# Performance work log

Measured on AMD Instinct MI355X. Metric: run time of the kernel, lower is better.

## Reference

```python
"""Hybrid bidirectional encoder layer (Hymba-style parallel head groups) applied to two request batches with shared weights.

Inputs:  x_prompt (BATCH, SEQ, D_MODEL), x_sample (DEC_BATCH, DEC_SEQ, D_MODEL), per-layer weights stacked on a leading DEPTH axis.
Outputs: (y_prompt (BATCH, SEQ, D_MODEL), y_sample (DEC_BATCH, DEC_SEQ, D_MODEL)).

Per layer:
  h = RMSNorm(x); one combined input projection -> [q_A | k_A | v_A | q_B | k_B | v_B]
  mixer A: LongNet mixture of dilated sliding-window attentions, (window, dilation) in (128,1),(512,4),(2048,16),
           keys at offsets +-d, +-2d, ... up to window/2 on each side plus self, taken by stride; the three results are
           merged with weights proportional to their softmax denominators. QK-norm, ALiBi on true distance.
  mixer B: banded grouped-query attention, |t-s| <= 128, learned per-head sink logit, QK-norm, ALiBi.
  each mixer output is RMS-normalised, concatenated and passed through one output projection; residual add.
  channel mixer: RMSNorm -> up-projection (gate|value) -> centred depthwise conv (width 3) -> SiLU(gate)*value -> down; residual add.
"""
import jax, jax.numpy as jnp
from jax import lax
import numpy as np

D_MODEL = 1024
BATCH = 1
SEQ = 16384
DEPTH = 1
DEC_BATCH = 16
DEC_SEQ = 2048

HEAD_DIM = 64
N_HEADS_A = 8
N_HEADS_B = 8
N_KV_B = 2
WIDTH_A = N_HEADS_A * HEAD_DIM
WIDTH_B = N_HEADS_B * HEAD_DIM
KV_WIDTH_B = N_KV_B * HEAD_DIM
MIX_WIDTH = WIDTH_A + WIDTH_B
IN_WIDTH = 3 * WIDTH_A + WIDTH_B + 2 * KV_WIDTH_B
DILATED_CONFIGS = ((128, 1), (512, 4), (2048, 16))
WINDOW_B = 128
D_FF = 2816
CONV_WIDTH = 3
EPS = 1e-6
NEG_INF = -1e30


def alibi_slopes():
    n = N_HEADS_A + N_HEADS_B
    h = np.arange(1, n + 1, dtype=np.float32)
    s = np.exp2(-8.0 * h / n).astype(np.float32)
    return jnp.asarray(s[N_HEADS_B:]), jnp.asarray(s[:N_HEADS_B])


def rms_norm(x, g):
    xf = x.astype(jnp.float32)
    y = xf * lax.rsqrt(jnp.mean(xf * xf, axis=-1, keepdims=True) + EPS)
    return (y * g.astype(jnp.float32)).astype(x.dtype)


def banded_attention(q, k, v, key_valid, radius, dist_scale, slopes, sink=None):
    """Bidirectional banded attention with |offset| <= radius, computed in blocks of size radius.
    q: (N, L, G, R, dh); k, v: (N, L, G, dh); key_valid: (N, L) bool; slopes: (G, R);
    dist_scale converts offsets to true token distance for ALiBi; sink: (G, R) or None.
    Returns out (N, L, G, R, dh) float32 and log-denominator lse (N, L, G, R) float32."""
    n, L, G, R, dh = q.shape
    blk = radius
    nb = -(-L // blk)
    pad = nb * blk - L
    q = jnp.pad(q, ((0, 0), (0, pad), (0, 0), (0, 0), (0, 0)))
    kv_pad = ((0, 0), (blk, pad + blk), (0, 0), (0, 0))
    k = jnp.pad(k, kv_pad)
    v = jnp.pad(v, kv_pad)
    valid = jnp.pad(key_valid, ((0, 0), (blk, pad + blk)))

    def windows(a):
        a = a.reshape((n, nb + 2, blk) + a.shape[2:])
        return jnp.concatenate([a[:, :-2], a[:, 1:-1], a[:, 2:]], axis=2)

    kw, vw, mw = windows(k), windows(v), windows(valid)
    qb = q.reshape(n, nb, blk, G, R, dh)
    s = jnp.einsum('nbqgrd,nbkgd->nbgrqk', qb, kw).astype(jnp.float32) * (dh ** -0.5)
    rel = jnp.arange(3 * blk)[None, :] - blk - jnp.arange(blk)[:, None]
    dist = jnp.abs(rel).astype(jnp.float32) * dist_scale
    s = s - slopes.astype(jnp.float32)[:, :, None, None] * dist
    allowed = (jnp.abs(rel) <= radius)[None, None, None, None] & mw[:, :, None, None, None, :]
    s = jnp.where(allowed, s, NEG_INF)
    m = jnp.max(s, axis=-1)
    if sink is not None:
        sk = sink.astype(jnp.float32)[None, None, :, :, None]
        m = jnp.maximum(m, sk)
    p = jnp.exp(s - m[..., None])
    denom = jnp.sum(p, axis=-1)
    if sink is not None:
        denom = denom + jnp.exp(sk - m)
    o = jnp.einsum('nbgrqk,nbkgd->nbqgrd', p.astype(v.dtype), vw).astype(jnp.float32)
    denom_t = jnp.transpose(denom, (0, 1, 4, 2, 3))
    m_t = jnp.transpose(m, (0, 1, 4, 2, 3))
    o = o / denom_t[..., None]
    lse = m_t + jnp.log(denom_t)
    o = o.reshape(n, nb * blk, G, R, dh)[:, :L]
    lse = lse.reshape(n, nb * blk, G, R)[:, :L]
    return o, lse


def dilated_attention(q, k, v, slopes):
    """Mixture of dilated sliding windows. q, k, v: (B, S, H, dh); slopes: (H,). Returns (B, S, H, dh) float32."""
    b, S, H, dh = q.shape
    outs, lses = [], []
    for window, d in DILATED_CONFIGS:
        radius = window // (2 * d)
        Sd = -(-S // d) * d
        pad = ((0, 0), (0, Sd - S), (0, 0), (0, 0))

        def split(a):
            a = a.reshape((b, Sd // d, d) + a.shape[2:])
            a = jnp.swapaxes(a, 1, 2)
            return a.reshape((b * d, Sd // d) + a.shape[3:])

        def merge(a):
            a = a.reshape((b, d, Sd // d) + a.shape[2:])
            a = jnp.swapaxes(a, 1, 2)
            return a.reshape((b, Sd) + a.shape[3:])[:, :S]

        valid = jnp.broadcast_to(jnp.arange(Sd) < S, (b, Sd))
        qs = split(jnp.pad(q, pad))[:, :, :, None]
        ks = split(jnp.pad(k, pad))
        vs = split(jnp.pad(v, pad))
        o, lse = banded_attention(qs, ks, vs, split(valid), radius, float(d), slopes[:, None])
        outs.append(merge(o[:, :, :, 0]))
        lses.append(merge(lse[:, :, :, 0]))
    w = jax.nn.softmax(jnp.stack(lses, axis=0), axis=0)
    return jnp.sum(w[..., None] * jnp.stack(outs, axis=0), axis=0)


def encoder_layer(x, norm1, w_in, q_norm_a, k_norm_a, q_norm_b, k_norm_b, sink_b,
                  out_norm_a, out_norm_b, w_out, norm2, w_up, conv_w, conv_b, w_down):
    b, S, _ = x.shape
    slopes_a, slopes_b = alibi_slopes()
    h = rms_norm(x, norm1)
    proj = h @ w_in
    cuts = [WIDTH_A, 2 * WIDTH_A, 3 * WIDTH_A, 3 * WIDTH_A + WIDTH_B, 3 * WIDTH_A + WIDTH_B + KV_WIDTH_B]
    qa, ka, va, qb, kb, vb = jnp.split(proj, cuts, axis=-1)

    qa = rms_norm(qa.reshape(b, S, N_HEADS_A, HEAD_DIM), q_norm_a)
    ka = rms_norm(ka.reshape(b, S, N_HEADS_A, HEAD_DIM), k_norm_a)
    va = va.reshape(b, S, N_HEADS_A, HEAD_DIM)
    ya = dilated_attention(qa, ka, va, slopes_a).astype(x.dtype).reshape(b, S, WIDTH_A)

    rep = N_HEADS_B // N_KV_B
    qb = rms_norm(qb.reshape(b, S, N_KV_B, rep, HEAD_DIM), q_norm_b)
    kb = rms_norm(kb.reshape(b, S, N_KV_B, HEAD_DIM), k_norm_b)
    vb = vb.reshape(b, S, N_KV_B, HEAD_DIM)
    valid = jnp.ones((b, S), dtype=bool)
    yb, _ = banded_attention(qb, kb, vb, valid, WINDOW_B, 1.0,
                             slopes_b.reshape(N_KV_B, rep), sink_b.reshape(N_KV_B, rep))
    yb = yb.astype(x.dtype).reshape(b, S, WIDTH_B)

    y = jnp.concatenate([rms_norm(ya, out_norm_a), rms_norm(yb, out_norm_b)], axis=-1)
    x = x + y @ w_out

    u = rms_norm(x, norm2) @ w_up
    half = CONV_WIDTH // 2
    up = jnp.pad(u, ((0, 0), (half, half), (0, 0)))
    c = conv_b
    for j in range(CONV_WIDTH):
        c = c + up[:, j:j + S] * conv_w[j]
    gate, val = jnp.split(c, 2, axis=-1)
    return x + (jax.nn.silu(gate) * val) @ w_down


def setup_inputs(seed: int = 0) -> dict:
    key = jax.random.key(seed)
    ks = jax.random.split(key, 20)
    f32 = jnp.float32

    def nrm(k, shape, scale):
        return jax.random.normal(k, shape, f32) * scale

    def gain(k, shape):
        return 1.0 + 0.02 * jax.random.normal(k, shape, f32)

    return {
        'x_prompt': nrm(ks[0], (BATCH, SEQ, D_MODEL), 1.0),
        'x_sample': nrm(ks[1], (DEC_BATCH, DEC_SEQ, D_MODEL), 1.0),
        'norm1': gain(ks[2], (DEPTH, D_MODEL)),
        'w_in': nrm(ks[3], (DEPTH, D_MODEL, IN_WIDTH), D_MODEL ** -0.5),
        'q_norm_a': gain(ks[4], (DEPTH, HEAD_DIM)),
        'k_norm_a': gain(ks[5], (DEPTH, HEAD_DIM)),
        'q_norm_b': gain(ks[6], (DEPTH, HEAD_DIM)),
        'k_norm_b': gain(ks[7], (DEPTH, HEAD_DIM)),
        'sink_b': nrm(ks[8], (DEPTH, N_HEADS_B), 0.1),
        'out_norm_a': gain(ks[9], (DEPTH, WIDTH_A)),
        'out_norm_b': gain(ks[10], (DEPTH, WIDTH_B)),
        'w_out': nrm(ks[11], (DEPTH, MIX_WIDTH, D_MODEL), MIX_WIDTH ** -0.5),
        'norm2': gain(ks[12], (DEPTH, D_MODEL)),
        'w_up': nrm(ks[13], (DEPTH, D_MODEL, 2 * D_FF), D_MODEL ** -0.5),
        'conv_w': nrm(ks[14], (DEPTH, CONV_WIDTH, 2 * D_FF), CONV_WIDTH ** -0.5),
        'conv_b': nrm(ks[15], (DEPTH, 2 * D_FF), 0.02),
        'w_down': nrm(ks[16], (DEPTH, D_FF, D_MODEL), D_FF ** -0.5),
    }


def reference(x_prompt, x_sample, norm1, w_in, q_norm_a, k_norm_a, q_norm_b, k_norm_b, sink_b,
              out_norm_a, out_norm_b, w_out, norm2, w_up, conv_w, conv_b, w_down):
    y_prompt = x_prompt
    y_sample = x_sample
    for l in range(DEPTH):
        layer_args = (norm1[l], w_in[l], q_norm_a[l], k_norm_a[l], q_norm_b[l], k_norm_b[l], sink_b[l],
                      out_norm_a[l], out_norm_b[l], w_out[l], norm2[l], w_up[l], conv_w[l], conv_b[l], w_down[l])
        y_prompt = encoder_layer(y_prompt, *layer_args)
        y_sample = encoder_layer(y_sample, *layer_args)
    return (y_prompt, y_sample)
```

## Files before the change

### kernel.hip

```cpp
#include <hip/hip_runtime.h>
#include <hip/hip_cooperative_groups.h>
#include <cstdio>
#include <cstdint>
namespace cg = cooperative_groups;
namespace pg8 {
#define PG8_LAS __attribute__((address_space(3)))
typedef unsigned short bf16_t;
typedef short bf16x8 __attribute__((ext_vector_type(8)));
typedef float f32x4 __attribute__((ext_vector_type(4)));
typedef unsigned u32x4 __attribute__((ext_vector_type(4)));
constexpr int BM = 256, BK = 64, HALF = 128, HTB = HALF * BK * 2  , STAGE_BYTES = 8 * HTB, NXCD = 8, WGM = 8;

__host__ __device__ __forceinline__ int lds_byte(int r, int c) { const int st = (r >> 4) * 2 + (c >> 5), rr = r & 15, cc = c & 31, ob = rr * 64 + cc * 2; return st * 1024 + (ob ^ (((ob >> 9) & 1) << 5)); }
__host__ __device__ __forceinline__ void stage_rc(int b, int& R, int& C) { const int st = b / 1024, sb = b % 1024, swz = sb ^ (((sb >> 9) & 1) << 5); R = (st >> 1) * 16 + swz / 64; C = (st & 1) * 32 + (swz % 64) / 2; }
__host__ __device__ __forceinline__ int perm32(int rho) { const int n = rho >> 4, i = rho & 15; return 8 * (i >> 2) + 4 * n + (i & 3); }

struct Unit { int pm, pn; };
struct Gemm { const bf16_t* A; const bf16_t* Bt; int M, N, K; int a_tile_rows; };

struct StaticOrder {
    int nM, nN, nwg, G, c;
    __host__ __device__ void init(int M, int N, int G_, int c_) { nM = M / BM; nN = N / BM; nwg = nM * nN; G = G_; c = c_; }
    __host__ __device__ bool next(int i, Unit& u) const {
        const long L = (long)i * G + c; if (L >= nwg) return false;
// ... 69 lines not shown
                if (fq == 0) unsafeAtomicAdd(ssq + gr, s);
                asm volatile("" ::: "memory"); }
    }
};
struct EpiDown {
    static constexpr bool PERM = true, AFTER_DRAIN = false;
    const bf16_t* xb; float* out;
    __device__ __forceinline__ void operator()(f32x4 (&acc)[2][2][4][2], const Unit& u, int wr, int wc, int fr, int fq, int wid, int lane) const {
        const int col0 = u.pn * BM + wc * 32 + 8 * fq;
#pragma unroll
        for (int ai = 0; ai < 2; ++ai)
#pragma unroll
            for (int m = 0; m < 4; ++m) { const int gr = u.pm * BM + ai * HALF + wr * 64 + m * 16 + fr;
                float* o = out + (size_t)gr * DMODEL + col0; const bf16_t* xr = xb + (size_t)gr * DMODEL + col0;
#pragma unroll
                for (int bj = 0; bj < 2; ++bj) { const u32x4 w = *(const u32x4*)(xr + bj * HALF);
                    f32x4 a = {__uint_as_float(w.x << 16), __uint_as_float(w.x & 0xffff0000u), __uint_as_float(w.y << 16), __uint_as_float(w.y & 0xffff0000u)};
                    f32x4 b = {__uint_as_float(w.z << 16), __uint_as_float(w.z & 0xffff0000u), __uint_as_float(w.w << 16), __uint_as_float(w.w & 0xffff0000u)};
                    a += acc[ai][bj][m][0]; b += acc[ai][bj][m][1]; *(f32x4*)(o + bj * HALF) = a; *(f32x4*)(o + bj * HALF + 4) = b; }
                asm volatile("" ::: "memory"); }
    }
};
__device__ __forceinline__ bool seq_first(int gr) { return gr == 0 || (gr >= MPROMPT && (gr & 2047) == 0); }
__device__ __forceinline__ bool seq_last(int gr) { return gr >= MPROMPT - 1 && (gr & 2047) == 2047; }
struct EpiUp {
    static constexpr bool PERM = true, AFTER_DRAIN = false;
    bf16_t* H; const float* ssq; const float* cw; const float* cb; PG8_LAS float* xch;
    __device__ __forceinline__ void operator()(f32x4 (&acc)[2][2][4][2], const Unit& u, int wr, int wc, int fr, int fq, int wid, int lane) const {
        const int lr0 = wr * 64 + fr, gr0 = 254 * u.pm - 1 + lr0;
#pragma unroll
        for (int ai = 0; ai < 2; ++ai)
#pragma unroll
            for (int m = 0; m < 4; ++m) { int gr = gr0 + ai * HALF + m * 16; gr = gr < 0 ? 0 : (gr > MTOK - 1 ? MTOK - 1 : gr);
                const float rs = __builtin_amdgcn_rsqf(ssq[gr] * (1.0f / DMODEL) + 1e-6f);
#pragma unroll
                for (int bj = 0; bj < 2; ++bj)
#pragma unroll
                    for (int n = 0; n < 2; ++n) acc[ai][bj][m][n] *= rs; }
#pragma unroll
        for (int ai = 0; ai < 2; ++ai) {
            if (fr == 0) { PG8_LAS float* p = xch + ((wid * 2 + ai) * 2 + 0) * 64 + 8 * fq;
#pragma unroll
                for (int bj = 0; bj < 2; ++bj)
#pragma unroll
                    for (int n = 0; n < 2; ++n) *(PG8_LAS f32x4*)(p + bj * 32 + 4 * n) = acc[ai][bj][0][n]; }
            if (fr == 15) { PG8_LAS float* p = xch + ((wid * 2 + ai) * 2 + 1) * 64 + 8 * fq;
#pragma unroll
                for (int bj = 0; bj < 2; ++bj)
#pragma unroll
                    for (int n = 0; n < 2; ++n) *(PG8_LAS f32x4*)(p + bj * 32 + 4 * n) = acc[ai][bj][3][n]; }
        }
        asm volatile("s_waitcnt lgkmcnt(0)" ::: "memory"); __builtin_amdgcn_s_barrier(); asm volatile("" ::: "memory");
        const int ow = (1 - wr) * 4 + wc;
        const int srcP = ((lane & 48) | ((fr + 15) & 15)) * 4, srcN = ((lane & 48) | ((fr + 1) & 15)) * 4;
        const int ch0 = 128 * u.pn + 32 * wc + 8 * fq;
#pragma unroll
        for (int n = 0; n < 2; ++n) {
            f32x4 w0[2], w1[2], w2[2], bb[2];
#pragma unroll
            for (int bj = 0; bj < 2; ++bj) { const int ch = ch0 + 4 * n + bj * DFF_;
                w0[bj] = *(const f32x4*)(cw + ch); w1[bj] = *(const f32x4*)(cw + 2 * DFF_ + ch); w2[bj] = *(const f32x4*)(cw + 4 * DFF_ + ch); bb[bj] = *(const f32x4*)(cb + ch); }
#pragma unroll
            for (int ai = 0; ai < 2; ++ai) {
                const int aiT = wr == 1 ? ai : ai - 1, aiB = wr == 0 ? ai : ai + 1;
#pragma unroll
                for (int m = 0; m < 4; ++m) {
                    const int lr = lr0 + ai * HALF + m * 16, gr = gr0 + ai * HALF + m * 16;
                    const bool first = seq_first(gr), last = seq_last(gr);
                    f32x4 c[2];
#pragma unroll
                    for (int bj = 0; bj < 2; ++bj) {
                        const f32x4 cur = acc[ai][bj][m][n];
                        f32x4 pv, nx;
#pragma unroll
                        for (int e = 0; e < 4; ++e) {
                            const float sP = (m > 0 && fr == 15) ? acc[ai][bj][m > 0 ? m - 1 : 0][n][e] : cur[e];
                            const float sN = (m < 3 && fr == 0) ? acc[ai][bj][m < 3 ? m + 1 : 3][n][e] : cur[e];
                            pv[e] = __builtin_bit_cast(float, __builtin_amdgcn_ds_bpermute(srcP, __builtin_bit_cast(int, sP)));
                            nx[e] = __builtin_bit_cast(float, __builtin_amdgcn_ds_bpermute(srcN, __builtin_bit_cast(int, sN))); }
                        if (m == 0) { const f32x4 top = (aiT >= 0) ? *(const PG8_LAS f32x4*)(xch + ((ow * 2 + (aiT < 0 ? 0 : aiT)) * 2 + 1) * 64 + 8 * fq + bj * 32 + 4 * n) : (f32x4){0.f, 0.f, 0.f, 0.f}; if (fr == 0) pv = top; }
                        if (m == 3) { const f32x4 bot = (aiB <= 1) ? *(const PG8_LAS f32x4*)(xch + ((ow * 2 + (aiB > 1 ? 1 : aiB)) * 2 + 0) * 64 + 8 * fq + bj * 32 + 4 * n) : (f32x4){0.f, 0.f, 0.f, 0.f}; if (fr == 15) nx = bot; }
                        if (first) pv = (f32x4){0.f, 0.f, 0.f, 0.f};
                        if (last) nx = (f32x4){0.f, 0.f, 0.f, 0.f};
                        c[bj] = bb[bj] + w0[bj] * pv + w1[bj] * cur + w2[bj] * nx;
                    }
                    f32x4 hv;
#pragma unroll
                    for (int e = 0; e < 4; ++e) { const float g = c[0][e]; hv[e] = g * __builtin_amdgcn_rcpf(1.0f + __builtin_amdgcn_exp2f(-1.4426950408889634f * g)) * c[1][e]; }
                    f32x2 pk; pk.x = __builtin_bit_cast(float, cvtpk(hv[0], hv[1])); pk.y = __builtin_bit_cast(float, cvtpk(hv[2], hv[3]));
                    if (lr >= 1 && lr <= 254 && gr < MTOK) *(f32x2*)(H + (size_t)gr * DFF_ + ch0 + 4 * n) = pk;
                    asm volatile("" ::: "memory");
                }
            }
        }
    }
};
template <class Epi, class Sched, bool ALIGN_EPI = false, bool SP2 = false>
__device__ __forceinline__ void gemm_phase(PG8_LAS unsigned char* lds, const Gemm g, const Sched& S, const Epi& E) {
    int tid_ = threadIdx.x; asm volatile("" : "+v"(tid_));
    const int tid = tid_, wid = __builtin_amdgcn_readfirstlane(tid >> 6), lane = tid & 63, wr = wid >> 2, wc = wid & 3, fr = lane & 15, fq = lane >> 4;
    const int K = g.K, nt = K / BK;
    unsigned voffA[2], voffB[2];
#pragma unroll
    for (int i = 0; i < 2; ++i) { int R, C; stage_rc(tid * 16 + i * 8192, R, C); const int Rb = Epi::PERM ? ((R & ~31) + perm32(R & 31)) : R;
        voffA[i] = (unsigned)(R * K + C) * 2u; voffB[i] = (unsigned)(Rb * K + C) * 2u; }
    const size_t kstep = (size_t)(BK * 2);
    const size_t hstep = (size_t)HALF * K * 2;
    const size_t tstep = 2 * hstep; const size_t tstepA = (size_t)g.a_tile_rows * K * 2;
    const unsigned ldsw = (unsigned)wid * 1024u;
    const int aoff = lds_byte(wr * 64 + fr, fq * 8), boff = lds_byte(wc * 32 + fr, fq * 8);
#define PG8_SA(b, h) (((b) * 2 + (h)) * HTB)
#define PG8_SB(b, h) ((4 + (b) * 2 + (h)) * HTB)
#define PG8_STAGE(bufoff, gbase, voff) do { _Pragma("unroll") for (int _i = 0; _i < 2; ++_i) \
        __builtin_amdgcn_global_load_lds((const unsigned*)((const char*)(gbase) + (voff)[_i]), (PG8_LAS unsigned*)(lds + (bufoff) + ldsw + _i * 8192), 16, 0, 0); } while (0)
#define PG8_LDA(dst, b, h) do { _Pragma("unroll") for (int m = 0; m < 4; ++m) _Pragma("unroll") for (int k = 0; k < 2; ++k) dst[m][k] = *(const PG8_LAS bf16x8*)(lds + PG8_SA(b, h) + aoff + m * 2048 + k * 1024); } while (0)
#define PG8_LDB(dst, b, h) do { _Pragma("unroll") for (int n = 0; n < 2; ++n) _Pragma("unroll") for (int k = 0; k < 2; ++k) dst[n][k] = *(const PG8_LAS bf16x8*)(lds + PG8_SB(b, h) + boff + n * 2048 + k * 1024); } while (0)
#define PG8_MMA(ai, bj, At, Bt) do { __builtin_amdgcn_s_setprio(1); _Pragma("unroll") for (int m = 0; m < 4; ++m) _Pragma("unroll") for (int n = 0; n < 2; ++n) _Pragma("unroll") for (int k = 0; k < 2; ++k) \
        acc[ai][bj][m][n] = __builtin_amdgcn_mfma_f32_16x16x32_bf16(Bt[n][k], At[m][k], acc[ai][bj][m][n], 0, 0, 0); __builtin_amdgcn_s_setprio(0); } while (0)
#define PG8_WAIT_V(n) asm volatile("s_waitcnt vmcnt(" #n ")" ::: "memory")
#define PG8_WAIT_L(n) asm volatile("s_waitcnt lgkmcnt(" #n ")" ::: "memory")
#define PG8_BAR __builtin_amdgcn_s_barrier()
#define PG8_SCHED __builtin_amdgcn_sched_barrier(0)
    Unit cur, nxt; int ui = 0;
    if (!S.next(0, cur)) return;
    f32x4 acc[2][2][4][2];
#pragma unroll
    for (int a = 0; a < 2; ++a)
#pragma unroll
        for (int b = 0; b < 2; ++b)
#pragma unroll
            for (int m = 0; m < 4; ++m)
#pragma unroll
// ... 225 lines not shown
#pragma unroll
    for (int j = 0; j < 4; ++j) { const f32x4 gg = gr[64 * j]; o8[64 * j] = (unsigned long long)cvtpk(v[j].x * rstd * gg.x, v[j].y * rstd * gg.y) | ((unsigned long long)cvtpk(v[j].z * rstd * gg.z, v[j].w * rstd * gg.w) << 32); }
}

__device__ __forceinline__ void rms_rows4_to_bf16(const float* xrow, const float* g, bf16* orow, int lane) {
    f32x4 v[4][4]; float s[4];
#pragma unroll
    for (int k = 0; k < 4; ++k)
#pragma unroll
        for (int j = 0; j < 4; ++j) v[k][j] = ((const f32x4*)(xrow + (size_t)k * DM) + lane)[64 * j];
    f32x4 gg[4];
#pragma unroll
    for (int j = 0; j < 4; ++j) gg[j] = ((const f32x4*)g + lane)[64 * j];
#pragma unroll
    for (int k = 0; k < 4; ++k) { s[k] = 0.f;
#pragma unroll
        for (int j = 0; j < 4; ++j) s[k] += (v[k][j].x * v[k][j].x + v[k][j].y * v[k][j].y) + (v[k][j].z * v[k][j].z + v[k][j].w * v[k][j].w); }
#pragma unroll
    for (int o = 1; o < 64; o <<= 1) {
#pragma unroll
        for (int k = 0; k < 4; ++k) s[k] += __shfl_xor(s[k], o); }
#pragma unroll
    for (int k = 0; k < 4; ++k) { const float rstd = __builtin_amdgcn_rsqf(s[k] * (1.f / DM) + EPS);
        unsigned long long* o8 = (unsigned long long*)(orow + (size_t)k * DM) + lane;
#pragma unroll
        for (int j = 0; j < 4; ++j) o8[64 * j] = (unsigned long long)cvtpk(v[k][j].x * rstd * gg[j].x, v[k][j].y * rstd * gg[j].y) | ((unsigned long long)cvtpk(v[k][j].z * rstd * gg[j].z, v[k][j].w * rstd * gg[j].w) << 32); }
}

template <int NKEYS, int NTHR>
__device__ __forceinline__ void stage_load(v4u (&kr)[NKEYS * 8 / NTHR], v4u (&vr)[NKEYS * 8 / NTHR], const bf16* proj, int kcol, int vcol, int tok0, int dshift, int kidx0, int Ls, int t) {
    constexpr int NIT = NKEYS * 8 / NTHR;
    const int c = t & 7;
#pragma unroll
    for (int it = 0; it < NIT; ++it) { const int rho = (it * NTHR + t) >> 3, kidx = kidx0 + rho; const bool ok = (unsigned)kidx < (unsigned)Ls;
        const bf16* rowp = proj + (size_t)(tok0 + ((ok ? kidx : 0) << dshift)) * INW + 8 * c;
        kr[it] = *(const v4u*)(rowp + kcol); vr[it] = *(const v4u*)(rowp + vcol); }
}
template <int NKEYS, int NTHR>
__device__ __forceinline__ void stage_write(const v4u (&kr)[NKEYS * 8 / NTHR], const v4u (&vr)[NKEYS * 8 / NTHR], LAS unsigned char* Kl, LAS unsigned char* Vl, int t) {
    constexpr int NIT = NKEYS * 8 / NTHR;
    const int c = t & 7;
#pragma unroll
    for (int it = 0; it < NIT; ++it) { const int rho = (it * NTHR + t) >> 3;
        *(LAS v4u*)(Kl + rho * 128 + 16 * (c ^ ((rho >> 1) & 7))) = kr[it];
        *(LAS v4u*)(Vl + (c >> 2) * (NKEYS * 64) + rho * 64 + (c & 3) * 16) = vr[it]; }
}
__device__ __forceinline__ void load_q_raw(v4u (&raw)[4], const bf16* qrow, int lane) {
#pragma unroll
    for (int d0 = 0; d0 < 4; ++d0) raw[d0] = *(const v4u*)(qrow + 16 * d0 + 8 * (lane >> 5));
}
typedef short v4i16_t __attribute__((ext_vector_type(4)));
__device__ __forceinline__ s16x4 vtr(const LAS unsigned char* p) { return __builtin_bit_cast(s16x4, __builtin_amdgcn_ds_read_tr16_b64_v4i16((LAS v4i16_t*)p)); }
template <int R, bool BAND, bool EDGE, bool SAFE>
__device__ __forceinline__ void attn_tile(const bf16x8 (&kf)[4], const LAS unsigned char* vq0, int vhs, int j, int kidx_t0, int Ls, const bf16x8 (&qf)[4], float base, float nslope, float negM, f32x16 (&o)[2], float& l, int hi) {
    f32x16 s = {0.f, 0.f, 0.f, 0.f, 0.f, 0.f, 0.f, 0.f, 0.f, 0.f, 0.f, 0.f, 0.f, 0.f, 0.f, 0.f};
#pragma unroll
    for (int d0 = 0; d0 < 4; ++d0) s = __builtin_amdgcn_mfma_f32_32x32x16_bf16(kf[d0], qf[d0], s, 0, 0, 0);
    if (SAFE) {
#pragma unroll
        for (int r = 0; r < 16; ++r) s[r] += negM; }
    const float basej = base + (float)(32 * j);
    float pr[16];
#pragma unroll
    for (int r = 0; r < 16; ++r) { const float relf = basej + (float)((r & 3) + 8 * (r >> 2));
        float p = __builtin_amdgcn_exp2f(__builtin_fmaf(__builtin_fabsf(relf), nslope, s[r]));
        if (BAND) p = (__builtin_fabsf(relf) <= (float)R) ? p : 0.f;
        if (EDGE) { const int kidx = kidx_t0 + 32 * j + (r & 3) + 8 * (r >> 2) + 4 * hi; p = ((unsigned)kidx < (unsigned)Ls) ? p : 0.f; }
        l += p; pr[r] = p; }
    v4u w0, w1; w0.x = cvtpk(pr[0], pr[1]); w0.y = cvtpk(pr[2], pr[3]); w0.z = cvtpk(pr[4], pr[5]); w0.w = cvtpk(pr[6], pr[7]);
    w1.x = cvtpk(pr[8], pr[9]); w1.y = cvtpk(pr[10], pr[11]); w1.z = cvtpk(pr[12], pr[13]); w1.w = cvtpk(pr[14], pr[15]);
    const bf16x8 pa0 = __builtin_bit_cast(bf16x8, w0), pa1 = __builtin_bit_cast(bf16x8, w1);
    const LAS unsigned char* vq = vq0 + j * 2048;
#pragma unroll
    for (int dh = 0; dh < 2; ++dh)
#pragma unroll
        for (int s2 = 0; s2 < 2; ++s2) { const s16x4 lo = vtr(vq + dh * vhs + s2 * 1024), h4 = vtr(vq + dh * vhs + s2 * 1024 + 512);
            const bf16x8 vf = (bf16x8){lo[0], lo[1], lo[2], lo[3], h4[0], h4[1], h4[2], h4[3]};
            o[dh] = __builtin_amdgcn_mfma_f32_32x32x16_bf16(s2 ? pa1 : pa0, vf, o[dh], 0, 0, 0); }
}
template <int NT, int R, bool EDGE, bool SAFE>
__device__ __forceinline__ void attn_task(const LAS unsigned char* Kl, const LAS unsigned char* Vl, int vhs, int row0, int kidx_t0, int Ls, const bf16x8 (&qf)[4], float slope2, float negM, f32x16 (&o)[2], float& l, int lane) {
    const int q = lane & 31, hi = lane >> 5;
    const LAS unsigned char* vp = Vl + row0 * 64 + (4 * hi + ((lane & 15) >> 2)) * 64 + (16 * ((lane >> 4) & 1) + 4 * (lane & 3)) * 2;
    const int sw = (q >> 1) & 7;
    const LAS unsigned char* kp0 = Kl + (row0 + q) * 128 + 16 * ((0 + hi) ^ sw); const LAS unsigned char* kp1 = Kl + (row0 + q) * 128 + 16 * ((2 + hi) ^ sw);
    const LAS unsigned char* kp2 = Kl + (row0 + q) * 128 + 16 * ((4 + hi) ^ sw); const LAS unsigned char* kp3 = Kl + (row0 + q) * 128 + 16 * ((6 + hi) ^ sw);
    float base = (float)(4 * hi - R - q); asm volatile("" : "+v"(base));
    const float nslope = -slope2;
#define LOADK(dst, jj) do { dst[0] = *(const LAS bf16x8*)(kp0 + (jj) * 4096); dst[1] = *(const LAS bf16x8*)(kp1 + (jj) * 4096); dst[2] = *(const LAS bf16x8*)(kp2 + (jj) * 4096); dst[3] = *(const LAS bf16x8*)(kp3 + (jj) * 4096); } while (0)
    bf16x8 kf[4];
    LOADK(kf, 0);
    attn_tile<R, true, EDGE, SAFE>(kf, vp, vhs, 0, kidx_t0, Ls, qf, base, nslope, negM, o, l, hi);
#pragma unroll 1
    for (int j = 1; j < NT - 1; ++j) {
        LOADK(kf, j);
        attn_tile<R, false, EDGE, SAFE>(kf, vp, vhs, j, kidx_t0, Ls, qf, base, nslope, negM, o, l, hi);
    }
    LOADK(kf, NT - 1);
    attn_tile<R, true, EDGE, SAFE>(kf, vp, vhs, NT - 1, kidx_t0, Ls, qf, base, nslope, negM, o, l, hi);
#undef LOADK
}
__device__ __forceinline__ void store_partial(const f32x16 (&o)[2], float l, bf16* OB, float* LB, int tokq0, int dshift, int h, int lane) {
    const int hi = lane >> 5, d = lane & 31;
    l += __shfl_xor(l, 32);
    if (hi == 0) LB[(size_t)(tokq0 + (d << dshift)) * 8 + h] = l;
#pragma unroll
    for (int r = 0; r < 16; ++r) { const int qq = (r & 3) + 8 * (r >> 2) + 4 * hi; bf16* p = OB + (size_t)(tokq0 + (qq << dshift)) * 512 + h * 64 + d;
        p[0] = (bf16)(cvtpk(o[0][r], 0.f) & 0xffffu); p[32] = (bf16)(cvtpk(o[1][r], 0.f) & 0xffffu); }
}
struct AUnit { int tok0, dshift, Ls, cc, h, c; };
__device__ __forceinline__ AUnit decode_a(int su) {
    AUnit a; const int sidx = su / 48, k = su % 48, blk = sidx >> 3; a.h = sidx & 7; a.c = 2 - (k >> 4); a.dshift = 2 * a.c; const int kk = k & 15;
    int seq0, S, bis; if (blk < 8) { seq0 = 0; S = 16384; bis = blk; } else { seq0 = MP + 2048 * (blk - 8); S = 2048; bis = 0; }
    a.Ls = S >> a.dshift; const int cpb = 16 >> a.dshift  , res = kk / cpb; a.cc = bis * cpb + kk % cpb; a.tok0 = seq0 + res; return a;
}
struct BUnit { int seq0, S, lcb, g2; };
__device__ __forceinline__ BUnit decode_b(int u) {
    BUnit b; b.g2 = u / 768; const int cb = u % 768;
    if (cb < 256) { b.seq0 = 0; b.S = 16384; b.lcb = cb; } else { b.seq0 = MP + 2048 * ((cb - 256) >> 5); b.S = 2048; b.lcb = (cb - 256) & 31; } return b;
}

#define LDS_BAR() asm volatile("s_waitcnt lgkmcnt(0)\n\ts_barrier" ::: "memory")
#define xp (args.in[0])
#define xs (args.in[1])
#define norm1 (args.in[2])
#define w_in (args.in[3])
#define qna (args.in[4])
#define kna (args.in[5])
#define qnb (args.in[6])
#define knb (args.in[7])
#define sinkb (args.in[8])
#define ona (args.in[9])
#define onb (args.in[10])
#define w_out (args.in[11])
#define norm2 (args.in[12])
#define w_up (args.in[13])
#define conv_w (args.in[14])
#define conv_b (args.in[15])
#define w_down (args.in[16])
#define out (args.dout)
#define SSQ ((float*)(args.ws + WS_SSQ))
#define WIN ((bf16*)(args.ws + WS_WIN))
#define WOUT ((bf16*)(args.ws + WS_WOUT))
#define WUP ((bf16*)(args.ws + WS_WUP))
#define WDN ((bf16*)(args.ws + WS_WDN))
#define XN ((bf16*)(args.ws + WS_XN) + DM)
#define PROJ ((bf16*)(args.ws + WS_PROJ))
#define Y ((bf16*)(args.ws + WS_PROJ))
#define OA ((bf16*)(args.ws + WS_OA))
#define OB ((bf16*)(args.ws + WS_XN) + DM)
#define HB ((bf16*)(args.ws + WS_H))
#define LA ((float*)(args.ws + WS_LA))
#define LBp ((float*)(args.ws + WS_LA) + 3 * (size_t)M * 8)
struct Args { const float* in[17]; float* dout; unsigned char* ws; };
__global__ void __launch_bounds__(NWAVES * 64, 2) fwd_megakernel(Args args) {
    extern __shared__ __attribute__((aligned(16))) unsigned char lds_raw[];
    cg::grid_group grid = cg::this_grid();
    LAS unsigned char* lds = (LAS unsigned char*)lds_raw;
    const int tid = threadIdx.x, lane = tid & 63, wave = __builtin_amdgcn_readfirstlane(tid >> 6);
    const int G = gridDim.x, bx = blockIdx.x;
    if (tid < 2) ((LAS unsigned*)(lds + MISC_OFF))[tid] = 0u;
    const int gw = bx * NWAVES + wave, NGW = G * NWAVES;

    {
        LAS float* scr = (LAS float*)(lds + wave * 16384);
        constexpr int I_IN = (DM / 64) * (INW / 32), I_OUT = (DM / 64) * (DM / 32), I_UP = (DM / 64) * (UPW / 32), I_DN = (DFF / 64) * (DM / 32);
        for (int it = gw; it < I_IN + I_OUT + I_UP + I_DN; it += NGW) {
            int r = it;
            if (r < I_IN) { p0_transpose_item<2>(w_in, DM, INW, WIN, nullptr, scr, r, lane); continue; } r -= I_IN;
            if (r < I_OUT) { p0_transpose_item<0>(w_out, DM, DM, WOUT, nullptr, scr, r, lane); continue; } r -= I_OUT;
            if (r < I_UP) { p0_transpose_item<1>(w_up, DM, UPW, WUP, norm2, scr, r, lane); continue; } r -= I_UP;
            p0_transpose_item<0>(w_down, DFF, DM, WDN, nullptr, scr, r, lane);
        }
        for (int m = gw * 4; m < M; m += NGW * 4) rms_rows4_to_bf16(m < MP ? xp + (size_t)m * DM : xs + (size_t)(m - MP) * DM, norm1, XN + (size_t)m * DM, lane);
        if (bx == 0) for (int i = tid; i < XCD_BAR_WORDS; i += 512) ((unsigned*)(args.ws + WS_BAR))[i] = 0u;
        for (int i = bx * 512 + tid; i < M; i += G * 512) SSQ[i] = 0.f;
    }
    grid.sync();
    XcdBarrier bar = xcd_barrier_post((unsigned*)(args.ws + WS_BAR), (volatile LAS unsigned*)(lds + MISC_OFF));

    {
        pg8::Gemm g{XN, WIN, M, INW, DM, 256}; pg8::StaticOrder S; S.init(M, INW, G, bx);
        pg8::EpiProj E{PROJ, qna, kna, qnb, knb};
        pg8::gemm_phase<pg8::EpiProj, pg8::StaticOrder, PG8_ALIGN, PG8_SP2>(lds, g, S, E);
    }
    xcd_barrier(bar);

    {
        const float gqa = fabsf(qna[lane]), gka = fabsf(kna[lane]);
        const float boundA = __builtin_bit_cast(float, __builtin_amdgcn_readfirstlane(__builtin_bit_cast(int, 8.0f * wave_max(gqa) * wave_max(gka) * LOG2E)));
        const float negMa = boundA > 40.f ? -boundA : 0.f;
        {
            const int half = wave >> 2, w4 = wave & 3, th = tid & 255;
            LAS unsigned char* Kl = lds + half * 65536; LAS unsigned char* Vl = Kl + 32768;
            const int ubase = (G == 256) ? (bx & 7) * 576 + (bx >> 3) : bx, ustep = (G == 256) ? 32 : G, uend = (G == 256) ? (bx & 7) * 576 + 576 : 4608;
            v4u kr[8], vr[8], qraw[4]; AUnit nx = decode_a(2 * ubase + half);
            if (ubase < uend) { stage_load<256, 256>(kr, vr, PROJ, KA_OFF + nx.h * 64, VA_OFF + nx.h * 64, nx.tok0, nx.dshift, 128 * nx.cc - 64, nx.Ls, th);
                load_q_raw(qraw, PROJ + (size_t)(nx.tok0 + ((128 * nx.cc + 32 * w4 + (lane & 31)) << nx.dshift)) * INW + QA_OFF + nx.h * 64, lane); }
            for (int u = ubase; u < uend; u += ustep) {
                const AUnit a = nx;
                LDS_BAR();
                stage_write<256, 256>(kr, vr, Kl, Vl, th);
                bf16x8 qf[4];
#pragma unroll
                for (int d0 = 0; d0 < 4; ++d0) qf[d0] = __builtin_bit_cast(bf16x8, qraw[d0]);
                LDS_BAR();
                if (u + ustep < uend) { nx = decode_a(2 * (u + ustep) + half);
                    stage_load<256, 256>(kr, vr, PROJ, KA_OFF + nx.h * 64, VA_OFF + nx.h * 64, nx.tok0, nx.dshift, 128 * nx.cc - 64, nx.Ls, th);
                    load_q_raw(qraw, PROJ + (size_t)(nx.tok0 + ((128 * nx.cc + 32 * w4 + (lane & 31)) << nx.dshift)) * INW + QA_OFF + nx.h * 64, lane); }
                const int iq0 = 128 * a.cc + 32 * w4;
                f32x16 o[2]; float l = 0.f;
#pragma unroll
                for (int r = 0; r < 16; ++r) { o[0][r] = 0.f; o[1][r] = 0.f; }
                const float slope2 = exp2f(-0.5f * (float)(a.h + 9)) * (float)(1 << a.dshift) * LOG2E;
                const bool edge = iq0 - 64 < 0 || iq0 + 96 > a.Ls;
                if (__builtin_expect(negMa != 0.f, 0)) { if (edge) attn_task<5, 64, true, true>(Kl, Vl, 256 * 64, 32 * w4, iq0 - 64, a.Ls, qf, slope2, negMa, o, l, lane); else attn_task<5, 64, false, true>(Kl, Vl, 256 * 64, 32 * w4, iq0 - 64, a.Ls, qf, slope2, negMa, o, l, lane); }
                else if (edge) attn_task<5, 64, true, false>(Kl, Vl, 256 * 64, 32 * w4, iq0 - 64, a.Ls, qf, slope2, 0.f, o, l, lane);
                else attn_task<5, 64, false, false>(Kl, Vl, 256 * 64, 32 * w4, iq0 - 64, a.Ls, qf, slope2, 0.f, o, l, lane);
                asm volatile("s_nop 15\n\ts_nop 7" ::: "memory");
                store_partial(o, l, OA + (size_t)a.c * M * 512, LA + (size_t)a.c * M * 8, a.tok0 + (iq0 << a.dshift), a.dshift, a.h, lane);
            }
        }
        const float gqb = fabsf(qnb[lane]), gkb = fabsf(knb[lane]);
        const float boundB = __builtin_bit_cast(float, __builtin_amdgcn_readfirstlane(__builtin_bit_cast(int, 8.0f * wave_max(gqb) * wave_max(gkb) * LOG2E)));
        const float negMb = boundB > 40.f ? -boundB : 0.f;
        {
            LAS unsigned char* Kb = lds; LAS unsigned char* Vb = lds + 40960;
            const int ubase = (G == 256) ? (bx & 7) * 192 + (bx >> 3) : bx, ustep = (G == 256) ? 32 : G, uend = (G == 256) ? (bx & 7) * 192 + 192 : 1536;
            v4u kr[5], vr[5], qraw[4]; BUnit nx = decode_b(ubase);
            if (ubase < uend) { stage_load<320, 512>(kr, vr, PROJ, KB_OFF + nx.g2 * 64, VB_OFF + nx.g2 * 64, nx.seq0, 0, 64 * nx.lcb - 128, nx.S, tid);
                load_q_raw(qraw, PROJ + (size_t)(nx.seq0 + 64 * nx.lcb + 32 * (wave & 1) + (lane & 31)) * INW + QB_OFF + (4 * nx.g2 + (wave >> 1)) * 64, lane); }
            for (int u = ubase; u < uend; u += ustep) {
                const BUnit b = nx;
                LDS_BAR();
                stage_write<320, 512>(kr, vr, Kb, Vb, tid);
                bf16x8 qf[4];
#pragma unroll
                for (int d0 = 0; d0 < 4; ++d0) qf[d0] = __builtin_bit_cast(bf16x8, qraw[d0]);
                LDS_BAR();
                if (u + ustep < uend) { nx = decode_b(u + ustep);
                    stage_load<320, 512>(kr, vr, PROJ, KB_OFF + nx.g2 * 64, VB_OFF + nx.g2 * 64, nx.seq0, 0, 64 * nx.lcb - 128, nx.S, tid);
                    load_q_raw(qraw, PROJ + (size_t)(nx.seq0 + 64 * nx.lcb + 32 * (wave & 1) + (lane & 31)) * INW + QB_OFF + (4 * nx.g2 + (wave >> 1)) * 64, lane); }
                const int hb = 4 * b.g2 + (wave >> 1), iq0 = 64 * b.lcb + 32 * (wave & 1);
                f32x16 o[2]; float l = 0.f;
#pragma unroll
                for (int r = 0; r < 16; ++r) { o[0][r] = 0.f; o[1][r] = 0.f; }
                const float slope2 = exp2f(-0.5f * (float)(hb + 1)) * LOG2E;
                const bool edge = iq0 - 128 < 0 || iq0 + 160 > b.S;
                if (__builtin_expect(negMb != 0.f, 0)) { if (edge) attn_task<9, 128, true, true>(Kb, Vb, 320 * 64, 32 * (wave & 1), iq0 - 128, b.S, qf, slope2, negMb, o, l, lane); else attn_task<9, 128, false, true>(Kb, Vb, 320 * 64, 32 * (wave & 1), iq0 - 128, b.S, qf, slope2, negMb, o, l, lane); }
                else if (edge) attn_task<9, 128, true, false>(Kb, Vb, 320 * 64, 32 * (wave & 1), iq0 - 128, b.S, qf, slope2, 0.f, o, l, lane);
                else attn_task<9, 128, false, false>(Kb, Vb, 320 * 64, 32 * (wave & 1), iq0 - 128, b.S, qf, slope2, 0.f, o, l, lane);
                asm volatile("s_nop 15\n\ts_nop 7" ::: "memory");
                store_partial(o, l, OB, LBp, b.seq0 + iq0, 0, hb, lane);
            }
        }
        xcd_barrier(bar);
        {
            const int hh = lane >> 3;
            const float sinkterm = __builtin_amdgcn_exp2f(sinkb[hh] * LOG2E + negMb);
            const f32x4 ga0 = *(const f32x4*)(ona + 8 * lane), ga1 = *(const f32x4*)(ona + 8 * lane + 4), gb0 = *(const f32x4*)(onb + 8 * lane), gb1 = *(const f32x4*)(onb + 8 * lane + 4);
            for (int m0 = gw * 4; m0 < M; m0 += NGW * 4) {
                v4u wa[4][3], wb[4]; float la[4], lb[4];
#pragma unroll
                for (int k = 0; k < 4; ++k) { const int m = m0 + k; la[k] = 0.f;
#pragma unroll
                    for (int c = 0; c < 3; ++c) { wa[k][c] = *(const v4u*)(OA + ((size_t)c * M + m) * 512 + 8 * lane); la[k] += LA[((size_t)c * M + m) * 8 + hh]; }
                    wb[k] = *(const v4u*)(OB + (size_t)m * 512 + 8 * lane); lb[k] = LBp[(size_t)m * 8 + hh] + sinkterm; }
                float ya[4][8], yb[4][8], sa[4], sb[4];
#pragma unroll
                for (int k = 0; k < 4; ++k) { const float ia = 1.0f / la[k], ib = 1.0f / lb[k];
                    ya[k][0] = (bf_lo(wa[k][0].x) + bf_lo(wa[k][1].x) + bf_lo(wa[k][2].x)) * ia; ya[k][1] = (bf_hi(wa[k][0].x) + bf_hi(wa[k][1].x) + bf_hi(wa[k][2].x)) * ia;
                    ya[k][2] = (bf_lo(wa[k][0].y) + bf_lo(wa[k][1].y) + bf_lo(wa[k][2].y)) * ia; ya[k][3] = (bf_hi(wa[k][0].y) + bf_hi(wa[k][1].y) + bf_hi(wa[k][2].y)) * ia;
                    ya[k][4] = (bf_lo(wa[k][0].z) + bf_lo(wa[k][1].z) + bf_lo(wa[k][2].z)) * ia; ya[k][5] = (bf_hi(wa[k][0].z) + bf_hi(wa[k][1].z) + bf_hi(wa[k][2].z)) * ia;
                    ya[k][6] = (bf_lo(wa[k][0].w) + bf_lo(wa[k][1].w) + bf_lo(wa[k][2].w)) * ia; ya[k][7] = (bf_hi(wa[k][0].w) + bf_hi(wa[k][1].w) + bf_hi(wa[k][2].w)) * ia;
                    yb[k][0] = bf_lo(wb[k].x) * ib; yb[k][1] = bf_hi(wb[k].x) * ib; yb[k][2] = bf_lo(wb[k].y) * ib; yb[k][3] = bf_hi(wb[k].y) * ib;
                    yb[k][4] = bf_lo(wb[k].z) * ib; yb[k][5] = bf_hi(wb[k].z) * ib; yb[k][6] = bf_lo(wb[k].w) * ib; yb[k][7] = bf_hi(wb[k].w) * ib;
                    sa[k] = 0.f; sb[k] = 0.f;
#pragma unroll
                    for (int i = 0; i < 8; ++i) { sa[k] += ya[k][i] * ya[k][i]; sb[k] += yb[k][i] * yb[k][i]; } }
#pragma unroll
                for (int o = 1; o < 64; o <<= 1) {
#pragma unroll
                    for (int k = 0; k < 4; ++k) { sa[k] += __shfl_xor(sa[k], o); sb[k] += __shfl_xor(sb[k], o); } }
#pragma unroll
                for (int k = 0; k < 4; ++k) { const int m = m0 + k;
                    const float ra = __builtin_amdgcn_rsqf(sa[k] * (1.f / 512.f) + EPS), rb = __builtin_amdgcn_rsqf(sb[k] * (1.f / 512.f) + EPS);
                    v4u oa, ob;
                    oa.x = cvtpk(ya[k][0] * ra * ga0.x, ya[k][1] * ra * ga0.y); oa.y = cvtpk(ya[k][2] * ra * ga0.z, ya[k][3] * ra * ga0.w); oa.z = cvtpk(ya[k][4] * ra * ga1.x, ya[k][5] * ra * ga1.y); oa.w = cvtpk(ya[k][6] * ra * ga1.z, ya[k][7] * ra * ga1.w);
                    ob.x = cvtpk(yb[k][0] * rb * gb0.x, yb[k][1] * rb * gb0.y); ob.y = cvtpk(yb[k][2] * rb * gb0.z, yb[k][3] * rb * gb0.w); ob.z = cvtpk(yb[k][4] * rb * gb1.x, yb[k][5] * rb * gb1.y); ob.w = cvtpk(yb[k][6] * rb * gb1.z, yb[k][7] * rb * gb1.w);
                    *(v4u*)(Y + (size_t)m * DM + 8 * lane) = oa; *(v4u*)(Y + (size_t)m * DM + 512 + 8 * lane) = ob; }
            }
        }
    }
    xcd_barrier(bar);

    {
        pg8::Gemm g{Y, WOUT, M, DM, DM, 256}; pg8::StaticOrder S; S.init(M, DM, G, bx);
        pg8::EpiOut E{xp, xs, XN, SSQ};
        pg8::gemm_phase<pg8::EpiOut, pg8::StaticOrder, PG8_ALIGN, PG8_SP2>(lds, g, S, E);
    }
    xcd_barrier(bar);

    {
        pg8::Gemm g{XN - DM, WUP, UP_TILES_M * 256, UPW, DM, 254}; pg8::StaticOrder S; S.init(UP_TILES_M * 256, UPW, G, bx);
        pg8::EpiUp E{HB, SSQ, conv_w, conv_b, (LAS float*)(lds + XCH_OFF)};
        pg8::gemm_phase<pg8::EpiUp, pg8::StaticOrder, true, PG8_SP2>(lds, g, S, E);
    }
    xcd_barrier(bar);

    {
        pg8::Gemm g{HB, WDN, M, DM, DFF, 256}; pg8::StaticOrder S; S.init(M, DM, G, bx);
        pg8::EpiDown E{XN, out};
        pg8::gemm_phase<pg8::EpiDown, pg8::StaticOrder, PG8_ALIGN, PG8_SP2>(lds, g, S, E);
    }
}

#undef out
#undef xp
#undef xs
extern "C" void kernel_launch(void* const* d_in, const int* in_sizes, int n_in, void* d_out, int out_size, void* d_ws, size_t ws_size, hipStream_t stream) {
    static int grid = 0;
    if (grid == 0) {
        if (n_in != 17 || out_size != M * DM || ws_size < WS_END) { fprintf(stderr, "kernel_launch: unexpected shapes (n_in %d out %d ws %zu)\n", n_in, out_size, ws_size); grid = -1; return; }
        int dev = 0, cus = 0, per_cu = 0;
        hipGetDevice(&dev); hipDeviceGetAttribute(&cus, hipDeviceAttributeMultiprocessorCount, dev);
        if (hipFuncSetAttribute((const void*)fwd_megakernel, hipFuncAttributeMaxDynamicSharedMemorySize, LDS_BYTES) != hipSuccess) { fprintf(stderr, "kernel_launch: hipFuncSetAttribute failed\n"); grid = -1; return; }
        if (hipOccupancyMaxActiveBlocksPerMultiprocessor(&per_cu, (const void*)fwd_megakernel, NWAVES * 64, LDS_BYTES) != hipSuccess || per_cu < 1) { fprintf(stderr, "kernel_launch: occupancy query says %d\n", per_cu); per_cu = 1; }
        (void)hipGetLastError();
        grid = cus;
        fprintf(stderr, "kernel_launch: grid %d (per_cu %d)\n", grid, per_cu);
    }
    if (grid < 0) return;
    Args a{};
    for (int i = 0; i < 17; ++i) a.in[i] = (const float*)d_in[i];
    a.dout = (float*)d_out; a.ws = (unsigned char*)d_ws;
    void* kargs[] = {&a};
    hipError_t e = hipLaunchCooperativeKernel((const void*)fwd_megakernel, dim3(grid), dim3(NWAVES * 64), kargs, LDS_BYTES, stream);
    if (e != hipSuccess) fprintf(stderr, "kernel_launch: cooperative launch failed: %s\n", hipGetErrorString(e));
}
```

Before: 1.606 ms.

## Use DPP row shifts, prefetch V fragments, vectorise partial stores, drop grid sync

Several unrelated micro-optimisations land together. Conv-neighbour exchanges in the up-projection epilogue switch from ds_bpermute to DPP row shifts. Attention tiles issue their V transposed LDS reads up front so they overlap the QK MFMAs, and swap MFMA operand order so the output layout allows 64-bit vectorised partial stores. The first grid.sync is replaced by an XCD barrier whose counters are now zeroed by a host-side memset, and a few divisions and exp2f calls become shifts and hardware exp2. The risks are correctness of the DPP row-shift boundary handling, the transposed output layout, and the barrier-initialisation ordering.

```diff
diff --git a/kernel.hip b/kernel.hip
--- a/kernel.hip
+++ b/kernel.hip
@@ -145,7 +145,6 @@
         }
         asm volatile("s_waitcnt lgkmcnt(0)" ::: "memory"); __builtin_amdgcn_s_barrier(); asm volatile("" ::: "memory");
         const int ow = (1 - wr) * 4 + wc;
-        const int srcP = ((lane & 48) | ((fr + 15) & 15)) * 4, srcN = ((lane & 48) | ((fr + 1) & 15)) * 4;
         const int ch0 = 128 * u.pn + 32 * wc + 8 * fq;
 #pragma unroll
         for (int n = 0; n < 2; ++n) {
@@ -169,8 +168,8 @@
                         for (int e = 0; e < 4; ++e) {
                             const float sP = (m > 0 && fr == 15) ? acc[ai][bj][m > 0 ? m - 1 : 0][n][e] : cur[e];
                             const float sN = (m < 3 && fr == 0) ? acc[ai][bj][m < 3 ? m + 1 : 3][n][e] : cur[e];
-                            pv[e] = __builtin_bit_cast(float, __builtin_amdgcn_ds_bpermute(srcP, __builtin_bit_cast(int, sP)));
-                            nx[e] = __builtin_bit_cast(float, __builtin_amdgcn_ds_bpermute(srcN, __builtin_bit_cast(int, sN))); }
+                            pv[e] = __builtin_bit_cast(float, __builtin_amdgcn_update_dpp(0, __builtin_bit_cast(int, sP), 0x121  , 0xf, 0xf, false));
+                            nx[e] = __builtin_bit_cast(float, __builtin_amdgcn_update_dpp(0, __builtin_bit_cast(int, sN), 0x12f  , 0xf, 0xf, false)); }
                         if (m == 0) { const f32x4 top = (aiT >= 0) ? *(const PG8_LAS f32x4*)(xch + ((ow * 2 + (aiT < 0 ? 0 : aiT)) * 2 + 1) * 64 + 8 * fq + bj * 32 + 4 * n) : (f32x4){0.f, 0.f, 0.f, 0.f}; if (fr == 0) pv = top; }
                         if (m == 3) { const f32x4 bot = (aiB <= 1) ? *(const PG8_LAS f32x4*)(xch + ((ow * 2 + (aiB > 1 ? 1 : aiB)) * 2 + 0) * 64 + 8 * fq + bj * 32 + 4 * n) : (f32x4){0.f, 0.f, 0.f, 0.f}; if (fr == 15) nx = bot; }
                         if (first) pv = (f32x4){0.f, 0.f, 0.f, 0.f};
@@ -502,7 +501,11 @@
 typedef short v4i16_t __attribute__((ext_vector_type(4)));
 __device__ __forceinline__ s16x4 vtr(const LAS unsigned char* p) { return __builtin_bit_cast(s16x4, __builtin_amdgcn_ds_read_tr16_b64_v4i16((LAS v4i16_t*)p)); }
 template <int R, bool BAND, bool EDGE, bool SAFE>
-__device__ __forceinline__ void attn_tile(const bf16x8 (&kf)[4], const LAS unsigned char* vq0, int vhs, int j, int kidx_t0, int Ls, const bf16x8 (&qf)[4], float base, float nslope, float negM, f32x16 (&o)[2], float& l, int hi) {
+__device__ __forceinline__ void attn_tile(const bf16x8 (&kf)[4], unsigned vaddr, int vhs, int j, int kidx_t0, int Ls, const bf16x8 (&qf)[4], float base, float nslope, float negM, f32x16 (&o)[2], float& l, int hi) {
+    s16x4 vl[4], vh[4];
+    asm volatile("ds_read_b64_tr_b16 %0, %8\n\tds_read_b64_tr_b16 %1, %8 offset:512\n\tds_read_b64_tr_b16 %2, %8 offset:1024\n\tds_read_b64_tr_b16 %3, %8 offset:1536\n\t"
+                 "ds_read_b64_tr_b16 %4, %9\n\tds_read_b64_tr_b16 %5, %9 offset:512\n\tds_read_b64_tr_b16 %6, %9 offset:1024\n\tds_read_b64_tr_b16 %7, %9 offset:1536"
+                 : "=&v"(vl[0]), "=&v"(vh[0]), "=&v"(vl[1]), "=&v"(vh[1]), "=&v"(vl[2]), "=&v"(vh[2]), "=&v"(vl[3]), "=&v"(vh[3]) : "v"(vaddr), "v"(vaddr + (unsigned)vhs) : "memory");
     f32x16 s = {0.f, 0.f, 0.f, 0.f, 0.f, 0.f, 0.f, 0.f, 0.f, 0.f, 0.f, 0.f, 0.f, 0.f, 0.f, 0.f};
 #pragma unroll
     for (int d0 = 0; d0 < 4; ++d0) s = __builtin_amdgcn_mfma_f32_32x32x16_bf16(kf[d0], qf[d0], s, 0, 0, 0);
@@ -520,18 +523,18 @@
     v4u w0, w1; w0.x = cvtpk(pr[0], pr[1]); w0.y = cvtpk(pr[2], pr[3]); w0.z = cvtpk(pr[4], pr[5]); w0.w = cvtpk(pr[6], pr[7]);
     w1.x = cvtpk(pr[8], pr[9]); w1.y = cvtpk(pr[10], pr[11]); w1.z = cvtpk(pr[12], pr[13]); w1.w = cvtpk(pr[14], pr[15]);
     const bf16x8 pa0 = __builtin_bit_cast(bf16x8, w0), pa1 = __builtin_bit_cast(bf16x8, w1);
-    const LAS unsigned char* vq = vq0 + j * 2048;
+    asm volatile("s_waitcnt lgkmcnt(0)" : "+v"(vl[0]), "+v"(vh[0]), "+v"(vl[1]), "+v"(vh[1]), "+v"(vl[2]), "+v"(vh[2]), "+v"(vl[3]), "+v"(vh[3]) :: "memory");
 #pragma unroll
     for (int dh = 0; dh < 2; ++dh)
 #pragma unroll
-        for (int s2 = 0; s2 < 2; ++s2) { const s16x4 lo = vtr(vq + dh * vhs + s2 * 1024), h4 = vtr(vq + dh * vhs + s2 * 1024 + 512);
+        for (int s2 = 0; s2 < 2; ++s2) { const s16x4 lo = vl[2 * dh + s2], h4 = vh[2 * dh + s2];
             const bf16x8 vf = (bf16x8){lo[0], lo[1], lo[2], lo[3], h4[0], h4[1], h4[2], h4[3]};
-            o[dh] = __builtin_amdgcn_mfma_f32_32x32x16_bf16(s2 ? pa1 : pa0, vf, o[dh], 0, 0, 0); }
+            o[dh] = __builtin_amdgcn_mfma_f32_32x32x16_bf16(vf, s2 ? pa1 : pa0, o[dh], 0, 0, 0); }
 }
 template <int NT, int R, bool EDGE, bool SAFE>
 __device__ __forceinline__ void attn_task(const LAS unsigned char* Kl, const LAS unsigned char* Vl, int vhs, int row0, int kidx_t0, int Ls, const bf16x8 (&qf)[4], float slope2, float negM, f32x16 (&o)[2], float& l, int lane) {
     const int q = lane & 31, hi = lane >> 5;
-    const LAS unsigned char* vp = Vl + row0 * 64 + (4 * hi + ((lane & 15) >> 2)) * 64 + (16 * ((lane >> 4) & 1) + 4 * (lane & 3)) * 2;
+    const unsigned va0 = (unsigned)(uintptr_t)(Vl + row0 * 64 + (4 * hi + ((lane & 15) >> 2)) * 64 + (16 * ((lane >> 4) & 1) + 4 * (lane & 3)) * 2);
     const int sw = (q >> 1) & 7;
     const LAS unsigned char* kp0 = Kl + (row0 + q) * 128 + 16 * ((0 + hi) ^ sw); const LAS unsigned char* kp1 = Kl + (row0 + q) * 128 + 16 * ((2 + hi) ^ sw);
     const LAS unsigned char* kp2 = Kl + (row0 + q) * 128 + 16 * ((4 + hi) ^ sw); const LAS unsigned char* kp3 = Kl + (row0 + q) * 128 + 16 * ((6 + hi) ^ sw);
@@ -540,29 +543,32 @@
 #define LOADK(dst, jj) do { dst[0] = *(const LAS bf16x8*)(kp0 + (jj) * 4096); dst[1] = *(const LAS bf16x8*)(kp1 + (jj) * 4096); dst[2] = *(const LAS bf16x8*)(kp2 + (jj) * 4096); dst[3] = *(const LAS bf16x8*)(kp3 + (jj) * 4096); } while (0)
     bf16x8 kf[4];
     LOADK(kf, 0);
-    attn_tile<R, true, EDGE, SAFE>(kf, vp, vhs, 0, kidx_t0, Ls, qf, base, nslope, negM, o, l, hi);
+    attn_tile<R, true, EDGE, SAFE>(kf, va0, vhs, 0, kidx_t0, Ls, qf, base, nslope, negM, o, l, hi);
 #pragma unroll 1
     for (int j = 1; j < NT - 1; ++j) {
         LOADK(kf, j);
-        attn_tile<R, false, EDGE, SAFE>(kf, vp, vhs, j, kidx_t0, Ls, qf, base, nslope, negM, o, l, hi);
+        attn_tile<R, false, EDGE, SAFE>(kf, va0 + j * 2048, vhs, j, kidx_t0, Ls, qf, base, nslope, negM, o, l, hi);
     }
     LOADK(kf, NT - 1);
-    attn_tile<R, true, EDGE, SAFE>(kf, vp, vhs, NT - 1, kidx_t0, Ls, qf, base, nslope, negM, o, l, hi);
+    attn_tile<R, true, EDGE, SAFE>(kf, va0 + (NT - 1) * 2048, vhs, NT - 1, kidx_t0, Ls, qf, base, nslope, negM, o, l, hi);
 #undef LOADK
 }
-__device__ __forceinline__ void store_partial(const f32x16 (&o)[2], float l, bf16* OB, float* LB, int tokq0, int dshift, int h, int lane) {
-    const int hi = lane >> 5, d = lane & 31;
+__device__ __forceinline__ void store_partial(const f32x16 (&o)[2], float l, bf16* OBuf, float* LB, int tokq0, int dshift, int h, int lane) {
+    const int hi = lane >> 5, q = lane & 31; const size_t tok = (size_t)(tokq0 + (q << dshift));
     l += __shfl_xor(l, 32);
-    if (hi == 0) LB[(size_t)(tokq0 + (d << dshift)) * 8 + h] = l;
-#pragma unroll
-    for (int r = 0; r < 16; ++r) { const int qq = (r & 3) + 8 * (r >> 2) + 4 * hi; bf16* p = OB + (size_t)(tokq0 + (qq << dshift)) * 512 + h * 64 + d;
-        p[0] = (bf16)(cvtpk(o[0][r], 0.f) & 0xffffu); p[32] = (bf16)(cvtpk(o[1][r], 0.f) & 0xffffu); }
+    if (hi == 0) LB[tok * 8 + h] = l;
+    bf16* p = OBuf + tok * 512 + h * 64 + 4 * hi;
+#pragma unroll
+    for (int dh = 0; dh < 2; ++dh)
+#pragma unroll
+        for (int g = 0; g < 4; ++g) { unsigned long long w = (unsigned long long)cvtpk(o[dh][4 * g], o[dh][4 * g + 1]) | ((unsigned long long)cvtpk(o[dh][4 * g + 2], o[dh][4 * g + 3]) << 32);
+            *(unsigned long long*)(p + 32 * dh + 8 * g) = w; }
 }
 struct AUnit { int tok0, dshift, Ls, cc, h, c; };
 __device__ __forceinline__ AUnit decode_a(int su) {
     AUnit a; const int sidx = su / 48, k = su % 48, blk = sidx >> 3; a.h = sidx & 7; a.c = 2 - (k >> 4); a.dshift = 2 * a.c; const int kk = k & 15;
     int seq0, S, bis; if (blk < 8) { seq0 = 0; S = 16384; bis = blk; } else { seq0 = MP + 2048 * (blk - 8); S = 2048; bis = 0; }
-    a.Ls = S >> a.dshift; const int cpb = 16 >> a.dshift  , res = kk / cpb; a.cc = bis * cpb + kk % cpb; a.tok0 = seq0 + res; return a;
+    a.Ls = S >> a.dshift; const int lcpb = 4 - a.dshift  , res = kk >> lcpb; a.cc = (bis << lcpb) + (kk & ((1 << lcpb) - 1)); a.tok0 = seq0 + res; return a;
 }
 struct BUnit { int seq0, S, lcb, g2; };
 __device__ __forceinline__ BUnit decode_b(int u) {
@@ -611,6 +617,9 @@
     const int G = gridDim.x, bx = blockIdx.x;
     if (tid < 2) ((LAS unsigned*)(lds + MISC_OFF))[tid] = 0u;
     const int gw = bx * NWAVES + wave, NGW = G * NWAVES;
+    __syncthreads();
+    XcdBarrier bar = xcd_barrier_post((unsigned*)(args.ws + WS_BAR), (volatile LAS unsigned*)(lds + MISC_OFF));
+    if (args.ws == nullptr) grid.sync();
 
     {
         LAS float* scr = (LAS float*)(lds + wave * 16384);
@@ -623,11 +632,9 @@
             p0_transpose_item<0>(w_down, DFF, DM, WDN, nullptr, scr, r, lane);
         }
         for (int m = gw * 4; m < M; m += NGW * 4) rms_rows4_to_bf16(m < MP ? xp + (size_t)m * DM : xs + (size_t)(m - MP) * DM, norm1, XN + (size_t)m * DM, lane);
-        if (bx == 0) for (int i = tid; i < XCD_BAR_WORDS; i += 512) ((unsigned*)(args.ws + WS_BAR))[i] = 0u;
         for (int i = bx * 512 + tid; i < M; i += G * 512) SSQ[i] = 0.f;
     }
-    grid.sync();
-    XcdBarrier bar = xcd_barrier_post((unsigned*)(args.ws + WS_BAR), (volatile LAS unsigned*)(lds + MISC_OFF));
+    xcd_barrier(bar);
 
     {
         pg8::Gemm g{XN, WIN, M, INW, DM, 256}; pg8::StaticOrder S; S.init(M, INW, G, bx);
@@ -662,7 +669,7 @@
                 f32x16 o[2]; float l = 0.f;
 #pragma unroll
                 for (int r = 0; r < 16; ++r) { o[0][r] = 0.f; o[1][r] = 0.f; }
-                const float slope2 = exp2f(-0.5f * (float)(a.h + 9)) * (float)(1 << a.dshift) * LOG2E;
+                const float slope2 = __builtin_amdgcn_exp2f(-0.5f * (float)(a.h + 9) + (float)a.dshift) * LOG2E;
                 const bool edge = iq0 - 64 < 0 || iq0 + 96 > a.Ls;
                 if (__builtin_expect(negMa != 0.f, 0)) { if (edge) attn_task<5, 64, true, true>(Kl, Vl, 256 * 64, 32 * w4, iq0 - 64, a.Ls, qf, slope2, negMa, o, l, lane); else attn_task<5, 64, false, true>(Kl, Vl, 256 * 64, 32 * w4, iq0 - 64, a.Ls, qf, slope2, negMa, o, l, lane); }
                 else if (edge) attn_task<5, 64, true, false>(Kl, Vl, 256 * 64, 32 * w4, iq0 - 64, a.Ls, qf, slope2, 0.f, o, l, lane);
@@ -695,7 +702,7 @@
                 f32x16 o[2]; float l = 0.f;
 #pragma unroll
                 for (int r = 0; r < 16; ++r) { o[0][r] = 0.f; o[1][r] = 0.f; }
-                const float slope2 = exp2f(-0.5f * (float)(hb + 1)) * LOG2E;
+                const float slope2 = __builtin_amdgcn_exp2f(-0.5f * (float)(hb + 1)) * LOG2E;
                 const bool edge = iq0 - 128 < 0 || iq0 + 160 > b.S;
                 if (__builtin_expect(negMb != 0.f, 0)) { if (edge) attn_task<9, 128, true, true>(Kb, Vb, 320 * 64, 32 * (wave & 1), iq0 - 128, b.S, qf, slope2, negMb, o, l, lane); else attn_task<9, 128, false, true>(Kb, Vb, 320 * 64, 32 * (wave & 1), iq0 - 128, b.S, qf, slope2, negMb, o, l, lane); }
                 else if (edge) attn_task<9, 128, true, false>(Kb, Vb, 320 * 64, 32 * (wave & 1), iq0 - 128, b.S, qf, slope2, 0.f, o, l, lane);
@@ -785,6 +792,7 @@
     for (int i = 0; i < 17; ++i) a.in[i] = (const float*)d_in[i];
     a.dout = (float*)d_out; a.ws = (unsigned char*)d_ws;
     void* kargs[] = {&a};
+    if (hipMemsetAsync((char*)d_ws + WS_BAR, 0, XCD_BAR_WORDS * 4, stream) != hipSuccess) { fprintf(stderr, "kernel_launch: hipMemsetAsync failed\n"); return; }
     hipError_t e = hipLaunchCooperativeKernel((const void*)fwd_megakernel, dim3(grid), dim3(NWAVES * 64), kargs, LDS_BYTES, stream);
     if (e != hipSuccess) fprintf(stderr, "kernel_launch: cooperative launch failed: %s\n", hipGetErrorString(e));
 }
```

After: 1.581 ms. Within noise of the previous version (-1.6%).
